# Optimization experiments

Hardware: AMD Instinct MI355X
Metric: run time of the kernel (lower is better)

The kernel has to match this reference:

```python
"""One layer of a hybrid autoregressive decoder trunk with a Griffin-style gated parallel merge.

x: (BATCH, SEQ, D_MODEL) float32 residual stream -> returns (BATCH, SEQ, D_MODEL).

Per layer:
  n = RMSNorm(h)
  ONE combined input projection n @ w_in, columns partitioned into
    [short-conv B | C | h] [NSA q] [k_cmp v_cmp] [k_sel v_sel] [k_win v_win] [NSA branch gates] [merge gate conv | merge gate attn]
  mixer A: y_a = W_conv_out( B * causal_depthwise_conv3( C * h ) )
  mixer B: native sparse attention (NoPE), GQA 16 q heads / 4 kv heads, three branches
           (compressed blocks, gathered top-k selected blocks, sliding window), each with its own K/V,
           combined per head by sigmoid gates, then W_attn_out
  merged: h = h + W_o( sigmoid(g_a) * y_a + sigmoid(g_b) * y_b )
  h = h + SwiGLU(RMSNorm(h))
Final RMSNorm.
"""
import jax, jax.numpy as jnp
from jax import lax
import numpy as np

D_MODEL = 1024
BATCH = 4
SEQ = 4096
DEPTH = 1

CONV_DIM = 512
CONV_WIDTH = 3
N_HEADS = 16
N_KV_HEADS = 4
HEAD_DIM = 64
GROUP = N_HEADS // N_KV_HEADS
CMP_LEN = 32
CMP_STRIDE = 16
CMP_HIDDEN = 256
SEL_LEN = 64
SEL_TOP = 16
WINDOW = 512
Q_BLOCK = 64
N_NSA_BRANCHES = 3
D_FF = -(-8 * D_MODEL // (3 * 256)) * 256
EPS = 1e-6

Q_COLS = N_HEADS * HEAD_DIM
KV_COLS = N_KV_HEADS * HEAD_DIM
IN_SIZES = (CONV_DIM, CONV_DIM, CONV_DIM, Q_COLS,
            KV_COLS, KV_COLS, KV_COLS, KV_COLS, KV_COLS, KV_COLS,
            N_NSA_BRANCHES * N_HEADS, D_MODEL, D_MODEL)
IN_COLS = sum(IN_SIZES)


def _split_points():
    pts, acc = [], 0
    for s in IN_SIZES[:-1]:
        acc += s
        pts.append(acc)
    return pts


def rmsnorm(x, g):
    xf = x.astype(jnp.float32)
    y = xf * lax.rsqrt(jnp.mean(xf * xf, axis=-1, keepdims=True) + EPS)
    return (y * g.astype(jnp.float32)).astype(x.dtype)


def masked_softmax(s, mask):
    s = jnp.where(mask, s.astype(jnp.float32), -jnp.inf)
    m = jnp.max(s, axis=-1, keepdims=True)
    m = jnp.where(jnp.isfinite(m), m, 0.0)
    e = jnp.exp(s - m)
    return e / jnp.maximum(jnp.sum(e, axis=-1, keepdims=True), 1e-30)


def short_conv_mixer(b_gate, c_gate, h_in, conv_w, w_out):
    S = h_in.shape[1]
    u = c_gate * h_in
    up = jnp.pad(u, ((0, 0), (CONV_WIDTH - 1, 0), (0, 0)))
    conv = sum(up[:, k:k + S, :] * conv_w[k] for k in range(CONV_WIDTH))
    return (b_gate * conv) @ w_out


def compress(kv, pos, w1, w2, n_cmp):
    B = kv.shape[0]
    idx = jnp.arange(n_cmp)[:, None] * CMP_STRIDE + jnp.arange(CMP_LEN)[None, :]
    blk = kv[:, idx] + pos[None, None, :, None, :]
    blk = blk.transpose(0, 3, 1, 2, 4).reshape(B, N_KV_HEADS, n_cmp, CMP_LEN * HEAD_DIM)
    return jax.nn.gelu(blk @ w1) @ w2


def overlap_matrix(n_cmp, n_sel):
    cs = np.arange(n_cmp)[:, None] * CMP_STRIDE
    ss = np.arange(n_sel)[None, :] * SEL_LEN
    ov = np.maximum(0, np.minimum(cs + CMP_LEN, ss + SEL_LEN) - np.maximum(cs, ss))
    return jnp.asarray(ov / CMP_LEN, dtype=jnp.float32)


def nsa_attention(q, k_cmp, v_cmp, k_sel, v_sel, k_win, v_win, overlap, n_top):
    B, _, _, S, _ = q.shape
    n_cmp = k_cmp.shape[2]
    n_sel = k_sel.shape[2]
    scale = HEAD_DIM ** -0.5
    cmp_end = jnp.arange(n_cmp) * CMP_STRIDE + CMP_LEN - 1
    blk_ids = jnp.arange(n_sel)
    bi = jnp.arange(B)[:, None, None]
    hi = jnp.arange(N_KV_HEADS)[None, :, None]

    def block(b):
        q0 = b * Q_BLOCK
        qb = lax.dynamic_slice_in_dim(q, q0, Q_BLOCK, axis=3)
        t = q0 + jnp.arange(Q_BLOCK)
        s = jnp.einsum('bhgqd,bhnd->bhgqn', qb, k_cmp) * scale
        p_cmp = masked_softmax(s, cmp_end[None, :] <= t[:, None])
        o_cmp = jnp.einsum('bhgqn,bhnd->bhgqd', p_cmp.astype(v_cmp.dtype), v_cmp)
        imp = jnp.einsum('bhgqn,nm->bhqm', p_cmp, overlap)
        cur = t // SEL_LEN
        forced = (blk_ids[None, :] == 0) | (blk_ids[None, :] == cur[:, None]) | (blk_ids[None, :] == cur[:, None] - 1)
        imp = jnp.where(forced, jnp.inf, imp)
        imp = jnp.where(blk_ids[None, :] * SEL_LEN <= t[:, None], imp, -jnp.inf)
        top_val, top_idx = lax.top_k(imp, n_top)
        blk_ok = top_val > -jnp.inf
        flat = top_idx.reshape(B, N_KV_HEADS, Q_BLOCK * n_top)
        ks = k_sel[bi, hi, flat].reshape(B, N_KV_HEADS, Q_BLOCK, n_top * SEL_LEN, HEAD_DIM)
        vs = v_sel[bi, hi, flat].reshape(B, N_KV_HEADS, Q_BLOCK, n_top * SEL_LEN, HEAD_DIM)
        kpos = top_idx[..., None] * SEL_LEN + jnp.arange(SEL_LEN)
        smask = (kpos <= t[None, None, :, None, None]) & blk_ok[..., None]
        smask = smask.reshape(B, N_KV_HEADS, Q_BLOCK, n_top * SEL_LEN)
        s = jnp.einsum('bhgqd,bhqkd->bhgqk', qb, ks) * scale
        p = masked_softmax(s, smask[:, :, None])
        o_sel = jnp.einsum('bhgqk,bhqkd->bhgqd', p.astype(vs.dtype), vs)
        kw = lax.dynamic_slice_in_dim(k_win, q0, Q_BLOCK + WINDOW, axis=2)
        vw = lax.dynamic_slice_in_dim(v_win, q0, Q_BLOCK + WINDOW, axis=2)
        wpos = q0 - WINDOW + jnp.arange(Q_BLOCK + WINDOW)
        diff = t[:, None] - wpos[None, :]
        wmask = (diff >= 0) & (diff < WINDOW) & (wpos[None, :] >= 0)
        s = jnp.einsum('bhgqd,bhkd->bhgqk', qb, kw) * scale
        p = masked_softmax(s, wmask)
        o_win = jnp.einsum('bhgqk,bhkd->bhgqd', p.astype(vw.dtype), vw)
        return jnp.stack([o_cmp, o_sel, o_win], axis=0)

    out = lax.map(block, jnp.arange(S // Q_BLOCK))
    out = out.transpose(1, 2, 0, 5, 3, 4, 6)
    return out.reshape(N_NSA_BRANCHES, B, S, N_HEADS, HEAD_DIM)


def setup_inputs(seed: int = 0) -> dict:
    key = jax.random.key(seed)
    ks = jax.random.split(key, 20)
    L = DEPTH
    nrm = lambda k, shape, fan_in: jax.random.normal(k, shape, jnp.float32) * (fan_in ** -0.5)
    gain = lambda k, shape: 1.0 + 0.05 * jax.random.normal(k, shape, jnp.float32)
    return {
        "x": jax.random.normal(ks[0], (BATCH, SEQ, D_MODEL), jnp.float32),
        "w_in": nrm(ks[1], (L, D_MODEL, IN_COLS), D_MODEL),
        "conv_w": nrm(ks[2], (L, CONV_WIDTH, CONV_DIM), CONV_WIDTH),
        "w_conv_out": nrm(ks[3], (L, CONV_DIM, D_MODEL), CONV_DIM),
        "cmp_pos_k": 0.1 * jax.random.normal(ks[4], (L, CMP_LEN, HEAD_DIM), jnp.float32),
        "cmp_w1_k": nrm(ks[5], (L, CMP_LEN * HEAD_DIM, CMP_HIDDEN), CMP_LEN * HEAD_DIM),
        "cmp_w2_k": nrm(ks[6], (L, CMP_HIDDEN, HEAD_DIM), CMP_HIDDEN),
        "cmp_pos_v": 0.1 * jax.random.normal(ks[7], (L, CMP_LEN, HEAD_DIM), jnp.float32),
        "cmp_w1_v": nrm(ks[8], (L, CMP_LEN * HEAD_DIM, CMP_HIDDEN), CMP_LEN * HEAD_DIM),
        "cmp_w2_v": nrm(ks[9], (L, CMP_HIDDEN, HEAD_DIM), CMP_HIDDEN),
        "w_attn_out": nrm(ks[10], (L, Q_COLS, D_MODEL), Q_COLS),
        "w_o": nrm(ks[11], (L, D_MODEL, D_MODEL), D_MODEL),
        "g_mix": gain(ks[12], (L, D_MODEL)),
        "g_ffn": gain(ks[13], (L, D_MODEL)),
        "w_gate": nrm(ks[14], (L, D_MODEL, D_FF), D_MODEL),
        "w_up": nrm(ks[15], (L, D_MODEL, D_FF), D_MODEL),
        "w_down": nrm(ks[16], (L, D_FF, D_MODEL), D_FF),
        "g_final": gain(ks[17], (D_MODEL,)),
    }


def reference(x, w_in, conv_w, w_conv_out, cmp_pos_k, cmp_w1_k, cmp_w2_k, cmp_pos_v, cmp_w1_v, cmp_w2_v,
              w_attn_out, w_o, g_mix, g_ffn, w_gate, w_up, w_down, g_final):
    B, S, _ = x.shape
    n_cmp = (S - CMP_LEN) // CMP_STRIDE + 1
    n_sel = S // SEL_LEN
    n_top = min(SEL_TOP, n_sel)
    overlap = overlap_matrix(n_cmp, n_sel)
    split_pts = _split_points()
    h = x
    for l in range(DEPTH):
        n = rmsnorm(h, g_mix[l])
        proj = n @ w_in[l]
        (b_gate, c_gate, h_conv, q, k_c, v_c, k_s, v_s, k_w, v_w,
         g_br, g_conv, g_attn) = jnp.split(proj, split_pts, axis=-1)
        y_conv = short_conv_mixer(b_gate, c_gate, h_conv, conv_w[l], w_conv_out[l])
        q = q.reshape(B, S, N_KV_HEADS, GROUP, HEAD_DIM).transpose(0, 2, 3, 1, 4)
        kvh = lambda t: t.reshape(B, S, N_KV_HEADS, HEAD_DIM)
        k_cmp = compress(kvh(k_c), cmp_pos_k[l], cmp_w1_k[l], cmp_w2_k[l], n_cmp)
        v_cmp = compress(kvh(v_c), cmp_pos_v[l], cmp_w1_v[l], cmp_w2_v[l], n_cmp)
        selb = lambda t: kvh(t).reshape(B, n_sel, SEL_LEN, N_KV_HEADS, HEAD_DIM).transpose(0, 3, 1, 2, 4)
        winp = lambda t: jnp.pad(kvh(t).transpose(0, 2, 1, 3), ((0, 0), (0, 0), (WINDOW, 0), (0, 0)))
        o_all = nsa_attention(q, k_cmp, v_cmp, selb(k_s), selb(v_s), winp(k_w), winp(v_w), overlap, n_top)
        br_gates = jax.nn.sigmoid(g_br).reshape(B, S, N_NSA_BRANCHES, N_HEADS)
        o = jnp.einsum('bsch,cbshd->bshd', br_gates, o_all).reshape(B, S, Q_COLS)
        y_attn = o @ w_attn_out[l]
        mix = jax.nn.sigmoid(g_conv) * y_conv + jax.nn.sigmoid(g_attn) * y_attn
        h = h + mix @ w_o[l]
        n = rmsnorm(h, g_ffn[l])
        h = h + (jax.nn.silu(n @ w_gate[l]) * (n @ w_up[l])) @ w_down[l]
    return rmsnorm(h, g_final)
```

## Files before the change

### kernel.hip

```cpp
#include <hip/hip_runtime.h>
#include <hip/hip_cooperative_groups.h>
#include <cstdio>
#include <cstdint>
namespace cg = cooperative_groups;

#define LAS __attribute__((address_space(3)))
typedef unsigned short bf16_t;
typedef short bf16x8 __attribute__((ext_vector_type(8)));
typedef short s16x4 __attribute__((ext_vector_type(4)));
typedef float f32x4 __attribute__((ext_vector_type(4)));
typedef float f32x16 __attribute__((ext_vector_type(16)));
typedef unsigned u32x4 __attribute__((ext_vector_type(4)));
typedef unsigned u32x2 __attribute__((ext_vector_type(2)));
typedef float f32x2_t __attribute__((ext_vector_type(2)));
typedef __bf16 bf16x2_t __attribute__((ext_vector_type(2)));

constexpr int MTOK = 16384, DM = 1024, SEQ = 4096, NB = 4;
constexpr int PP = 6400;
constexpr int INCOLS = 6192;
constexpr int C_B = 0, C_C = 512, C_H = 1024, C_Q = 1536, C_KC = 2560, C_VC = 2816, C_KS = 3072, C_VS = 3328, C_KW = 3584, C_VW = 3840,
              C_GBR = 4096, C_GCONV = 4144, C_GATTN = 5168;
constexpr int DFF = 2816;
constexpr float EPS = 1e-6f;
constexpr float LOG2E = 1.4426950408889634f;
constexpr float QSCALE = 0.125f * LOG2E;

constexpr size_t MiB = 1u << 20;
constexpr size_t WS_PART1 = 0;
constexpr size_t WS_PART2 = 1 * MiB;
constexpr size_t WS_BIAS = 2 * MiB;
constexpr size_t WS_BAR = 2 * MiB + 65536;
constexpr size_t WS_WIN = 3 * MiB;
constexpr size_t WS_WCONV = 16 * MiB;
constexpr size_t WS_WATTN = 17 * MiB;
constexpr size_t WS_WO = 19 * MiB;
constexpr size_t WS_WUP = 21 * MiB;
constexpr size_t WS_WDOWN = 32 * MiB;
constexpr size_t WS_W1 = 38 * MiB;
constexpr size_t WS_W2 = 40 * MiB;
constexpr size_t WS_HID = 41 * MiB;
constexpr size_t WS_KCMP = 45 * MiB;
constexpr size_t WS_PROJ = 46 * MiB;
constexpr size_t WS_H1F = 46 * MiB;
constexpr size_t WS_H1B = 110 * MiB;
constexpr size_t WS_ACT = 142 * MiB;
constexpr size_t WS_NEED = 246 * MiB;
constexpr size_t OUT_BC = 32 * MiB;

constexpr int LDS_BYTES = 147456;

__device__ __forceinline__ float bf2f(unsigned short v) { return __uint_as_float(((unsigned)v) << 16); }
__device__ __forceinline__ unsigned pk2(float lo, float hi) { f32x2_t v = {lo, hi}; bf16x2_t b = __builtin_convertvector(v, bf16x2_t); return __builtin_bit_cast(unsigned, b); }
__device__ __forceinline__ float ex2(float x) { return __builtin_amdgcn_exp2f(x); }
__device__ __forceinline__ float sigmoidf_(float x) { return __builtin_amdgcn_rcpf(1.0f + ex2(-x * LOG2E)); }
__device__ __forceinline__ float lo_bf(unsigned w) { return __uint_as_float(w << 16); }
__device__ __forceinline__ float hi_bf(unsigned w) { return __uint_as_float(w & 0xffff0000u); }

namespace pg8 {
constexpr int BM = 256, BK = 64, HALF = 128, HTB = HALF * BK * 2, STAGE_BYTES = 8 * HTB, NXCD = 8, WGM = 8;
__host__ __device__ __forceinline__ int lds_byte(int r, int c) { const int st = (r >> 4) * 2 + (c >> 5), rr = r & 15, cc = c & 31, ob = rr * 64 + cc * 2; return st * 1024 + (ob ^ (((ob >> 9) & 1) << 5)); }
__host__ __device__ __forceinline__ void stage_rc(int b, int& R, int& C) { const int st = b / 1024, sb = b % 1024, swz = sb ^ (((sb >> 9) & 1) << 5); R = (st >> 1) * 16 + swz / 64; C = (st & 1) * 32 + (swz % 64) / 2; }
__host__ __device__ __forceinline__ int perm32(int rho) { const int n = rho >> 4, i = rho & 15; return 8 * (i >> 2) + 4 * n + (i & 3); }

struct Unit { int pm, pn; };
struct Gemm { const bf16_t* A; const bf16_t* Bt; int M, N, K; int lda; int a_kstep; int amode; };

struct StaticOrder {
    int nM, nN, nwg, G, c;
    __host__ __device__ void init(int M, int N, int G_, int c_) { nM = M / BM; nN = N / BM; nwg = nM * nN; G = G_; c = c_; }
    __host__ __device__ bool next(int i, Unit& u) const {
        const long L = (long)i * G + c; if (L >= nwg) return false;
        int wgid = (int)L; { const int q = nwg / NXCD, r = nwg % NXCD, xcd = wgid % NXCD, off = wgid / NXCD; wgid = (xcd < r ? xcd * (q + 1) : r * (q + 1) + (xcd - r) * q) + off; }
        const int nig = WGM * nN, gid = wgid / nig, fm = gid * WGM, gsz = (nM - fm) < WGM ? (nM - fm) : WGM;
        u.pm = fm + ((wgid % nig) % gsz); u.pn = (wgid % nig) / gsz; return true;
    }
};

__device__ __forceinline__ const char* a_tile(const Gemm& g, const Unit& u) {
    if (g.amode == 1) return (const char*)g.A + ((size_t)(u.pm >> 2) * SEQ * PP + (size_t)u.pn * 256 + (size_t)(u.pm & 3) * 64) * 2;
    if (g.amode == 2) return (const char*)g.A + ((size_t)u.pn * 4096 * 256 + (size_t)u.pm * 256 * 256) * 2;
    return (const char*)g.A + (size_t)u.pm * 256 * (size_t)g.lda * 2;
}

template <class T, class = void> struct is_fused { static constexpr bool value = false; };
template <class T> struct is_fused<T, decltype((void)T::FUSED)> { static constexpr bool value = true; };
template <class Epi>
__device__ __forceinline__ void gemm_phase(LAS unsigned char* lds, const Gemm g, const StaticOrder& S, const Epi& E) {
#ifdef NO_GEMM
    return;
#endif
    int tid_ = threadIdx.x; asm volatile("" : "+v"(tid_));
    const int tid = tid_, wid = __builtin_amdgcn_readfirstlane(tid >> 6), lane = tid & 63, wr = wid >> 2, wc = wid & 3, fr = lane & 15, fq = lane >> 4;
    const int K = g.K, nt = K / BK;
    unsigned voffA[2], voffB[2];
#pragma unroll
    for (int i = 0; i < 2; ++i) { int R, C; stage_rc(tid * 16 + i * 8192, R, C); const int Rb = (R & ~31) + perm32(R & 31);
        voffA[i] = (unsigned)(R * g.lda + C) * 2u; voffB[i] = (unsigned)(Rb * K + C) * 2u; }
    const size_t kstepA = (size_t)g.a_kstep, kstepB = (size_t)(BK * 2);
    const size_t hstepA = (size_t)HALF * g.lda * 2, hstepB = (size_t)HALF * K * 2;
    const size_t tstepB = 2 * hstepB;
    const unsigned ldsw = (unsigned)wid * 1024u;
    const int aoff = lds_byte(wr * 64 + fr, fq * 8), boff = lds_byte(wc * 32 + fr, fq * 8);
// ... 60 lines not shown
    }
    PG8_WAIT_V(0);
    PG8_BAR;
    if constexpr (is_fused<Epi>::value) E.fused(acc, cur, wr, wc, fr, fq, lds, wid, lane);
#undef PG8_SA
#undef PG8_SB
#undef PG8_STAGE
#undef PG8_LDA
#undef PG8_LDB
#undef PG8_MMA
#undef PG8_WAIT_V
#undef PG8_WAIT_L
#undef PG8_BAR
#undef PG8_SCHED
}

typedef f32x4 Acc[2][2][4][2];
#define EPI_LOOP_BEGIN \
    _Pragma("unroll") for (int ai = 0; ai < 2; ++ai) _Pragma("unroll") for (int m = 0; m < 4; ++m) { const int row = u.pm * BM + wr * 64 + fr + ai * HALF + m * 16; \
    _Pragma("unroll") for (int bj = 0; bj < 2; ++bj) { const f32x4 v0 = acc[ai][bj][m][0], v1 = acc[ai][bj][m][1]; const int col = u.pn * BM + bj * HALF + wc * 32 + 8 * fq;
#define EPI_LOOP_END } }
__device__ __forceinline__ u32x4 pack8(const f32x4 a, const f32x4 b) { u32x4 w; w.x = pk2(a[0], a[1]); w.y = pk2(a[2], a[3]); w.z = pk2(b[0], b[1]); w.w = pk2(b[2], b[3]); return w; }

struct EpiProj { bf16_t* O; int ldc;
    __device__ __forceinline__ void operator()(const Acc& acc, const Unit& u, int wr, int wc, int fr, int fq) const {
        EPI_LOOP_BEGIN
            *(u32x4*)(O + (size_t)row * ldc + col) = pack8(v0, v1);
        EPI_LOOP_END
    } };
__device__ __forceinline__ float gelu_tanh(float x) {
    const float z = x * (1.0f + 0.044715f * x * x) * (2.0f * 0.7978845608028654f * LOG2E);
    return x * __builtin_amdgcn_rcpf(1.0f + ex2(-z));
}
struct EpiHid { bf16_t* O; const float* bias;
    __device__ __forceinline__ void operator()(const Acc& acc, const Unit& u, int wr, int wc, int fr, int fq) const {
        EPI_LOOP_BEGIN
            const int c = col - u.pn * BM; const float* bp = bias + u.pn * 256 + c;
            const f32x4 b0 = *(const f32x4*)bp, b1 = *(const f32x4*)(bp + 4);
            f32x4 a = v0 + b0, b = v1 + b1;
#pragma unroll
            for (int j = 0; j < 4; ++j) { a[j] = gelu_tanh(a[j]); b[j] = gelu_tanh(b[j]); }
            *(u32x4*)(O + (size_t)u.pn * 4096 * 256 + (size_t)row * 256 + c) = pack8(a, b);
        EPI_LOOP_END
    } };
struct EpiCmp { bf16_t* O;
    __device__ __forceinline__ void operator()(const Acc& acc, const Unit& u, int wr, int wc, int fr, int fq) const {
        EPI_LOOP_BEGIN
            const int c = col - u.pn * BM;
            if (c < 64) { u32x4 w = pack8(v0, v1); if ((row & 255) == 255) w = (u32x4){0u, 0u, 0u, 0u};
                *(u32x4*)(O + (size_t)u.pn * 4096 * 64 + (size_t)row * 64 + c) = w; }
        EPI_LOOP_END
// ... 256 lines not shown
__device__ __forceinline__ float hs_rowmax(const f32x16& p0, const f32x16& p1) {
    float a = hs_max3f(p0[0], p0[1], p1[0]), b = hs_max3f(p0[2], p0[3], p1[1]); a = hs_max3f(a, p1[2], p1[3]);
#pragma unroll
    for (int r = 4; r < 16; r += 4) { a = hs_max3f(a, p0[r], p0[r + 1]); b = hs_max3f(b, p0[r + 2], p0[r + 3]); a = hs_max3f(a, p1[r], p1[r + 1]); b = hs_max3f(b, p1[r + 2], p1[r + 3]); }
    const float m = hs_max2f(a, b);
    auto rr = __builtin_amdgcn_permlane32_swap(__float_as_uint(m), __float_as_uint(m), false, false);
    return hs_max2f(__uint_as_float(rr[0]), __uint_as_float(rr[1]));
}
__device__ __forceinline__ void hs_pv(f32x16* o, int vb, bf16x8 pa0, bf16x8 pa1, bf16x8 pa2, bf16x8 pa3) {
#pragma unroll
    for (int d0 = 0; d0 < 2; ++d0) { s16x4 lo[4], hi[4];
#pragma unroll
        for (int ks = 0; ks < 4; ++ks) {
            asm volatile("ds_read_b64_tr_b16 %0,%1 offset:%c2" : "=&v"(lo[ks]) : "v"(vb), "i"(d0 * 4096 + ks * 1024) : "memory");
            asm volatile("ds_read_b64_tr_b16 %0,%1 offset:%c2" : "=&v"(hi[ks]) : "v"(vb), "i"(d0 * 4096 + ks * 1024 + 512) : "memory"); }
        asm volatile("s_waitcnt lgkmcnt(0)" ::: "memory"); HS_SBAR();
#define HS_PK(k) (bf16x8){lo[k][0], lo[k][1], lo[k][2], lo[k][3], hi[k][0], hi[k][1], hi[k][2], hi[k][3]}
        o[d0] = MFMA32(pa0, HS_PK(0), o[d0]); o[d0] = MFMA32(pa1, HS_PK(1), o[d0]); o[d0] = MFMA32(pa2, HS_PK(2), o[d0]); o[d0] = MFMA32(pa3, HS_PK(3), o[d0]);
#undef HS_PK
    }
}
__device__ __forceinline__ void hs_pre_dma(char* shm, const bf16_t* ksb, int c0, int c1, int c2, int wid, int lane) {
    const unsigned lds0 = (unsigned)(uintptr_t)shm;
    const size_t koff = (size_t)lane * PP + wid * 8, voff = (size_t)(16 * (wid & 3) + (lane >> 2)) * PP + (wid >> 2) * 32 + (lane & 3) * 8 + (C_VS - C_KS);
    const unsigned kdst = lds0 + KB0 + wid * 1024, vdst = lds0 + VB0 + wid * 1024;
#define HS_SRC0(c) (ksb + (size_t)(((c) & 0x80) ? (C_KW - C_KS) : 0) + (size_t)(((c) == 0x7f) ? 0 : ((c) & 0x7f)) * 64 * PP)
    hs_glds16(HS_SRC0(c0) + koff, (unsigned)__builtin_amdgcn_readfirstlane(kdst));
    hs_glds16(HS_SRC0(c0) + voff, (unsigned)__builtin_amdgcn_readfirstlane(vdst));
    hs_glds16(HS_SRC0(c1) + koff, (unsigned)__builtin_amdgcn_readfirstlane(kdst + 8192));
    hs_glds16(HS_SRC0(c2) + koff, (unsigned)__builtin_amdgcn_readfirstlane(kdst + 16384));
#undef HS_SRC0
}
template <int THRL, bool DIS, bool PRE> __device__ __forceinline__ void run_branch(char* shm, const bf16x8* qr, const bf16_t* ksb, LAS const unsigned char* steps, const int NT,
                                                               const int qb, f32x16* o, float& l_out, const int wid, const int lane) {
    constexpr int SLOTB = 8192, NSLOT = 3;
    { unsigned long long p_ = (unsigned long long)ksb; asm volatile("" : "+s"(p_)); ksb = (const bf16_t*)p_; }
    const int r32 = lane & 31, hi = lane >> 5, tq = (wid & 1) * 32 + r32;
    const unsigned lds0 = (unsigned)(uintptr_t)shm;
    const unsigned long long mysel = *((LAS const unsigned long long*)((lds_cptr)shm + SELM) + tq);
    const int vcodes = (int)steps[lane];
    float* wsf = (float*)(shm + WSF) + wid * 32;
    const size_t koff = (size_t)lane * PP + wid * 8, voff = (size_t)(16 * (wid & 3) + (lane >> 2)) * PP + (wid >> 2) * 32 + (lane & 3) * 8 + (C_VS - C_KS);
    const unsigned kdst = lds0 + KB0 + wid * 1024, vdst = lds0 + VB0 + wid * 1024;
#define HS_CODE(t) ((int)__builtin_amdgcn_readlane(vcodes, (t)))
#define HS_SRC(c) (ksb + (size_t)(((c) & 0x80) ? (C_KW - C_KS) : 0) + (size_t)(((c) == 0x7f) ? 0 : ((c) & 0x7f)) * 64 * PP)
#define DMA_K(t, slot) do { const int c_ = HS_CODE(t); hs_glds16(HS_SRC(c_) + koff, (unsigned)__builtin_amdgcn_readfirstlane(kdst + (slot))); } while (0)
#define DMA_V(t, slot) do { const int c_ = HS_CODE(t); hs_glds16(HS_SRC(c_) + voff, (unsigned)__builtin_amdgcn_readfirstlane(vdst + (slot))); } while (0)
    const int vb0 = (int)(lds0 + VB0) + ((lane >> 4) & 1) * 32 + (lane & 3) * 8 + (4 * hi + ((lane & 15) >> 2)) * 64;
    const char* Kbase = shm + KB0; bf16x8 kf[8];
    const lds_cptr shm3 = (lds_cptr)shm; const lds_cptr kp0 = shm3 + KB0 + hi * 1024 + r32 * 16; const lds_cptr vp0 = shm3 + VB0 + ((lane >> 4) & 1) * 32 + (lane & 3) * 8 + (4 * hi + ((lane & 15) >> 2)) * 64;
    if (!PRE) { DMA_K(0, 0); DMA_V(0, 0); DMA_K(1, SLOTB); }
    float mhat = 0.f, l_reg = 0.f; f32x16 negm;
    { float z = 0.f; asm volatile("" : "+v"(z));
#pragma unroll
      for (int i = 0; i < 16; ++i) { o[0][i] = z; o[1][i] = z; negm[i] = z; } }
    asm volatile("" : "+v"(negm));
#define CMASK(P0, P1, t) do { const int c_ = HS_CODE(t); const bool isw_ = (c_ & 0x80) != 0; const int jj_ = c_ & 0x7f; \
        if (!DIS && c_ == 0x7f) { _Pragma("unroll") for (int r = 0; r < 16; ++r) { P0[r] = -INFINITY; P1[r] = -INFINITY; } } \
        int kind_ = 0; if (c_ != 0x7f) { if (jj_ == qb) kind_ = 1; else if (isw_ && jj_ == qb - 8) kind_ = 2; } \
        if (kind_) apply_mask(P0, P1, kind_ == 1 ? lowmask(tq + 1) : ~lowmask(tq + 1), hi); } while (0)
    bool resc = false;
#define START(P0, P1) do { const float rm = hs_rowmax(P0, P1); resc = false; \
        { const float dl = (rm > -INFINITY) ? rm : 0.f; mhat = hs_fadd(mhat, dl); \
          _Pragma("unroll") for (int r = 0; r < 16; ++r) { P0[r] = hs_fsub(P0[r], dl); P1[r] = hs_fsub(P1[r], dl); } \
          _Pragma("unroll") for (int r = 0; r < 16; ++r) negm[r] = -mhat; asm volatile("" : "+v"(negm)); } \
        _Pragma("unroll") for (int r = 0; r < 16; ++r) P0[r] = __builtin_amdgcn_exp2f(P0[r]); } while (0)
#define RESC() do { if (resc) { asm volatile("s_waitcnt lgkmcnt(0)" ::: "memory"); \
        _Pragma("unroll") for (int d_ = 0; d_ < 2; ++d_) _Pragma("unroll") for (int r = 0; r < 16; ++r) o[d_][r] *= wsf[crow(r, hi)]; } } while (0)
// ... 80 lines not shown
    { auto rr = __builtin_amdgcn_permlane32_swap(__float_as_uint(l_reg), __float_as_uint(l_reg), false, false); l_out = __uint_as_float(rr[0]) + __uint_as_float(rr[1]); }
    asm volatile("s_waitcnt lgkmcnt(0)\n\ts_barrier" ::: "memory");
#undef PKW
#undef PAF
#undef VFR
#undef PIN
#undef MX3
#undef GAPA
#undef GAPB
#undef EX
#undef VRD
#undef KRD
#undef STEP
#undef ENDW
#undef DMA_K
#undef DMA_V
#undef CMASK
#undef START
#undef RESC
#undef ROT
#undef HS_CODE
#undef HS_SRC
}
__device__ __forceinline__ void attn_unit(LAS unsigned char* lds, bf16_t* proj, const bf16_t* kcmp, const bf16_t* vcmp, int bh, int qb, int skipw) {
    int tid_ = threadIdx.x; asm volatile("" : "+v"(tid_));
    const int tid = tid_, lane = tid & 63, r = lane & 31, h = lane >> 5, wid = __builtin_amdgcn_readfirstlane(tid >> 6);
    const int b = bh >> 2, hk = bh & 3, g = wid >> 1, tq = (wid & 1) * 32 + r;
    const size_t row = (size_t)b * SEQ + (size_t)qb * 64 + tq;
    const int t = qb * 64 + tq;
    bf16_t* qp = proj + row * PP + C_Q + (hk * 4 + g) * 64;
    bf16x8 qreg[4];
#pragma unroll
    for (int d0 = 0; d0 < 4; ++d0) qreg[d0] = *(const bf16x8*)(qp + d0 * 16 + h * 8);
    const bf16x8* qr = qreg;
    float gate[3];
#pragma unroll
    for (int c = 0; c < 3; ++c) gate[c] = sigmoidf_(bf2f(proj[row * PP + C_GBR + c * 16 + hk * 4 + g]));
#ifdef GATE2X
    if (GATE2X & 1) gate[0] *= 2.f; if (GATE2X & 2) gate[1] *= 2.f; if (GATE2X & 4) gate[2] *= 2.f;
#endif
#ifdef GATEZ
    if (GATEZ & 1) gate[0] = 0.f; if (GATEZ & 2) gate[1] = 0.f; if (GATEZ & 4) gate[2] = 0.f;
#endif
    LAS float* wsf = (LAS float*)(lds + WSF) + wid * 32;
    LAS float* impw = (LAS float*)(lds + IMP) + (g * 64 + tq) * IMPW;
    const size_t krow = lane, kcol = wid * 8;
    const size_t vrow = 16 * (wid & 3) + (lane >> 2), vcol = 32 * (wid >> 2) + 8 * (lane & 3);
// ... 27 lines not shown
    __syncthreads();
    float carry = 0.f;
    float m1 = -1e30f, l1 = 0.f;
#pragma unroll 1
    for (int j = 0; j < 4; ++j) {
        const int cnt = nmax - 64 * j + 1; const unsigned long long allow = cnt <= 0 ? 0ull : lowmask(cnt);
        if (__all(allow == 0ull)) continue;
        tile_stats(m1, l1, CMP_KT(j), qr, allow, r, h);
    }
    l1 += __shfl_xor(l1, 32);
    const float invl = __builtin_amdgcn_rcpf(fmaxf(l1, 1e-30f));
#pragma unroll
    for (int i = 0; i < 16; ++i) { st.o0[i] = 0.f; st.o1[i] = 0.f; }
#pragma unroll 1
    for (int j = 0; j < 4; ++j) {
        const int cnt = nmax - 64 * j + 1; const unsigned long long allow = cnt <= 0 ? 0ull : lowmask(cnt);
        if (__all(allow == 0ull)) {
#pragma unroll
            for (int pos = 0; pos < 8; ++pos) impw[16 * j + 2 * pos + h] = (pos == 0 && h == 0) ? carry : 0.f;
            carry = 0.f; continue; }
        tile_exact(st.o0, st.o1, m1, invl, CMP_KT(j), CMP_VT(j), qr, allow, impw, carry, j, lane, r, h);
    }
    __syncthreads();
    hs_pre_dma((char*)lds, proj + (size_t)b * SEQ * PP + C_KS + hk * 64, 0, qb > 0 ? qb : 0x7f, qb > 1 ? qb - 1 : 0x7f, wid, lane);
#undef CMP_KT
#undef CMP_VT
    {
        unsigned long long wor = 0ull;
        const unsigned long long valid = lowmask(qb + 1);
        LAS const float* ib = (LAS const float*)(lds + IMP);
        unsigned key[8], T[8];
#pragma unroll
        for (int i = 0; i < 8; ++i) { const int q = wid * 8 + i;
            float v = ((ib[(0 * 64 + q) * IMPW + lane] + ib[(1 * 64 + q) * IMPW + lane]) + ib[(2 * 64 + q) * IMPW + lane]) + ib[(3 * 64 + q) * IMPW + lane];
            if (lane == 0 || lane == qb || lane == qb - 1) v = INFINITY;
            key[i] = (lane <= qb) ? __float_as_uint(fmaxf(v, 0.f)) : 0u; T[i] = 0u; }
        if (qb >= 16)
#pragma unroll 1
        for (int bb = 30; bb >= 0; --bb) {
#pragma unroll
            for (int i = 0; i < 8; ++i) { const unsigned cand = T[i] | (1u << bb);
                const int c = __popcll(__ballot(key[i] >= cand) & valid); T[i] = (c >= 16) ? cand : T[i]; }
        }
#pragma unroll
        for (int i = 0; i < 8; ++i) { const int q = wid * 8 + i;
            const unsigned long long gt = __ballot(key[i] > T[i]) & valid, eq = __ballot(key[i] == T[i]) & valid;
            const int need = 16 - __popcll(gt);
            const bool pick = ((eq >> lane) & 1ull) && (__popcll(eq & lowmask(lane)) < need);
            const unsigned long long msk = gt | __ballot(pick);
            if (lane == 0) *(LAS unsigned long long*)(lds + SELM + q * 8) = msk;
            wor |= msk; }
        if (lane == 0) *(LAS unsigned long long*)(lds + WMASK + wid * 8) = wor;
    }
    __syncthreads();
    unsigned long long un = 0ull;
#pragma unroll
    for (int w = 0; w < 8; ++w) un |= *(LAS const unsigned long long*)(lds + WMASK + w * 8);
    { const unsigned ulo = __builtin_amdgcn_readfirstlane((unsigned)un), uhi = __builtin_amdgcn_readfirstlane((unsigned)(un >> 32)); un = ((unsigned long long)uhi << 32) | ulo; }
    ACCUM_OUT(gate[0], true);
    {
        LAS unsigned char* steps = lds + STEPS + wid * 128;
        const int nsel = __popcll(un), j0w = qb >= 8 ? qb - 8 : 0, nwin = qb - j0w + 1;
        const int NTs = nsel < 4 ? 4 : nsel, NTw = nwin < 4 ? 4 : nwin;
        {
            const unsigned long long F = 1ull | (1ull << qb) | (qb > 0 ? (1ull << (qb - 1)) : 0ull), rest = un & ~F; const int nF = __popcll(F);
            if (lane == 0) { steps[0] = 0; if (qb > 0) steps[1] = (unsigned char)qb; if (qb > 1) steps[2] = (unsigned char)(qb - 1); }
            if ((rest >> lane) & 1ull) steps[nF + __popcll(rest & lowmask(lane))] = (unsigned char)lane;
        }
        if (lane >= nsel && lane < NTs) steps[lane] = (unsigned char)0x7f;
        if (lane < NTw) steps[64 + lane] = (unsigned char)(lane < nwin ? (0x80 | (j0w + lane)) : 0x7f);
        const bf16_t* ksb = proj + (size_t)b * SEQ * PP + C_KS + hk * 64;
        char* shm = (char*)lds;
        f32x16 ob[2]; float lt;
        run_branch<8, true, true>(shm, qr, ksb, steps, NTs, qb, ob, lt, wid, lane);
        {
            int t2 = threadIdx.x; asm volatile("" : "+v"(t2));
            const int lane2 = t2 & 63, r2 = lane2 & 31, h2 = lane2 >> 5, wid2 = __builtin_amdgcn_readfirstlane(t2 >> 6), g2 = wid2 >> 1, tq2 = (wid2 & 1) * 32 + r2;
            LAS float* wsf2 = (LAS float*)(lds + WSF) + wid2 * 32; LAS float* osl2 = (LAS float*)(lds + IMP + wid2 * (32 * IMPW * 4)) + lane2;
            const float g1 = sigmoidf_(bf2f(proj[((size_t)b * SEQ + (size_t)qb * 64 + tq2) * PP + C_GBR + 1 * 16 + hk * 4 + g2]));
            if (h2 == 0) wsf2[r2] = g1 * __builtin_amdgcn_rcpf(fmaxf(lt, 1e-30f));
#pragma unroll
            for (int i = 0; i < 16; ++i) { const float sc = wsf2[crow(i, h2)]; osl2[(i * 2) * 64] += ob[0][i] * sc; osl2[(i * 2 + 1) * 64] += ob[1][i] * sc; }
        }
        {
            int t3 = threadIdx.x; asm volatile("" : "+v"(t3));
            run_branch<8, false, false>(shm, qr, ksb, steps + 64, NTw, qb, ob, lt, __builtin_amdgcn_readfirstlane(t3 >> 6), t3 & 63);
        }
        st.o0 = ob[0]; st.o1 = ob[1]; st.l = lt;
    }
    {
        int t2 = threadIdx.x; asm volatile("" : "+v"(t2));
        const int lane2 = t2 & 63, r2 = lane2 & 31, h2 = lane2 >> 5, wid2 = __builtin_amdgcn_readfirstlane(t2 >> 6), g2 = wid2 >> 1, tq2 = (wid2 & 1) * 32 + r2;
        LAS float* wsf2 = (LAS float*)(lds + WSF) + wid2 * 32; LAS float* osl2 = (LAS float*)(lds + IMP + wid2 * (32 * IMPW * 4)) + lane2;
        const float g3 = sigmoidf_(bf2f(proj[((size_t)b * SEQ + (size_t)qb * 64 + tq2) * PP + C_GBR + 2 * 16 + hk * 4 + g2]));
// ... 97 lines not shown
}

struct Args {
    const float *x, *w_in, *conv_w, *w_conv_out, *pos_k, *w1_k, *w2_k, *pos_v, *w1_v, *w2_v, *w_attn_out, *w_o, *g_mix, *g_ffn, *w_gate, *w_up, *w_down, *g_final;
    float* out; unsigned char* ws; int probe; int pad;
};

__global__ void __launch_bounds__(512, 2) nsa_fwd(Args a) {
    extern __shared__ __attribute__((aligned(16))) unsigned char lds_raw[];
    LAS unsigned char* lds = (LAS unsigned char*)lds_raw;
    cg::grid_group grid = cg::this_grid();
    const int tid = threadIdx.x, lane = tid & 63, wave = __builtin_amdgcn_readfirstlane(tid >> 6);
    const int G = gridDim.x, bx = blockIdx.x;
    const int vcu = (G % 8 == 0) ? (bx % 8) * (G / 8) + bx / 8 : bx;
    unsigned char* ws = a.ws;
    volatile LAS unsigned* bst = (volatile LAS unsigned*)(lds + 143360);
    if (tid < 2) bst[tid] = 0u;
    __syncthreads();
    const XcdBarrier gbar = xcd_barrier_post((unsigned*)(ws + WS_BAR), bst);
#define SEAM() xcd_barrier(gbar)
    float* part1 = (float*)(ws + WS_PART1); float* part2 = (float*)(ws + WS_PART2); float* cbias = (float*)(ws + WS_BIAS);
    bf16_t* Win = (bf16_t*)(ws + WS_WIN); bf16_t* Wconv = (bf16_t*)(ws + WS_WCONV); bf16_t* Wattn = (bf16_t*)(ws + WS_WATTN); bf16_t* Wo = (bf16_t*)(ws + WS_WO);
    bf16_t* Wup = (bf16_t*)(ws + WS_WUP); bf16_t* Wdown = (bf16_t*)(ws + WS_WDOWN); bf16_t* W1 = (bf16_t*)(ws + WS_W1); bf16_t* W2 = (bf16_t*)(ws + WS_W2);
    bf16_t* hid = (bf16_t*)(ws + WS_HID); bf16_t* kcmp = (bf16_t*)(ws + WS_KCMP); bf16_t* proj = (bf16_t*)(ws + WS_PROJ);
    float* h1f = (float*)(ws + WS_H1F); bf16_t* h1b = (bf16_t*)(ws + WS_H1B); bf16_t* act = (bf16_t*)(ws + WS_ACT);
    bf16_t* nb = (bf16_t*)a.out; bf16_t* mix = (bf16_t*)a.out; bf16_t* bc = (bf16_t*)((unsigned char*)a.out + OUT_BC);

    {
        LAS float* scr = (LAS float*)(lds + wave * 16384);
        const int gw = vcu * 8 + wave, NGW = G * 8;
        constexpr int I_IN = 16 * 194, I_CONV = 8 * 32, I_ATT = 16 * 32, I_O = 16 * 32, I_G = 16 * 88, I_U = 16 * 88, I_D = 44 * 32, I_1 = 32 * 8, I_2 = 4 * 2;
        constexpr int NITEMS = I_IN + I_CONV + I_ATT + I_O + 2 * I_1 + 2 * I_2;
        for (int it = gw; it < NITEMS; it += NGW) {
            int q = it;
            if (q < I_IN) { const int kb = q / 194, nbk = q % 194, n0 = 32 * nbk; const float cs = (n0 >= C_Q && n0 < C_KC) ? QSCALE : 1.0f;
                transpose_item(a.w_in, 1024, INCOLS, Win, 1024, 64 * kb, n0, n0, a.g_mix, cs, scr, lane); continue; } q -= I_IN;
            if (q < I_CONV) { const int kb = q / 32, nbk = q % 32; transpose_item(a.w_conv_out, 512, 1024, Wconv, 512, 64 * kb, 32 * nbk, 32 * nbk, nullptr, 1.f, scr, lane); continue; } q -= I_CONV;
            if (q < I_ATT) { const int kb = q / 32, nbk = q % 32; transpose_item(a.w_attn_out, 1024, 1024, Wattn, 1024, 64 * kb, 32 * nbk, 32 * nbk, nullptr, 1.f, scr, lane); continue; } q -= I_ATT;
            if (q < I_O) { const int kb = q / 32, nbk = q % 32; transpose_item(a.w_o, 1024, 1024, Wo, 1024, 64 * kb, 32 * nbk, 32 * nbk, nullptr, 1.f, scr, lane); continue; } q -= I_O;
            if (q < I_1) { const int kb = q / 8, nbk = q % 8; transpose_item(a.w1_k, 2048, 256, W1, 2048, 64 * kb, 32 * nbk, 32 * nbk, nullptr, 1.f, scr, lane); continue; } q -= I_1;
            if (q < I_1) { const int kb = q / 8, nbk = q % 8; transpose_item(a.w1_v, 2048, 256, W1, 2048, 64 * kb, 32 * nbk, 256 + 32 * nbk, nullptr, 1.f, scr, lane); continue; } q -= I_1;
            if (q < I_2) { const int kb = q / 2, nbk = q % 2; transpose_item(a.w2_k, 256, 64, W2, 256, 64 * kb, 32 * nbk, 32 * nbk, nullptr, 1.f, scr, lane); continue; } q -= I_2;
            { const int kb = q / 2, nbk = q % 2; transpose_item(a.w2_v, 256, 64, W2, 256, 64 * kb, 32 * nbk, 256 + 32 * nbk, nullptr, 1.f, scr, lane); }
        }
        const int gt = vcu * 512 + tid, NGT = G * 512;
        for (int i = gt; i < 192 * 1024 / 8; i += NGT) *(u32x4*)(Win + (size_t)6208 * 1024 + (size_t)i * 8) = (u32x4){0u, 0u, 0u, 0u};
        for (int i = gt; i < 2 * 192 * 256 / 8; i += NGT) { const int half = i / (192 * 256 / 8), o = i % (192 * 256 / 8);
            *(u32x4*)(W2 + (size_t)(half * 256 + 64) * 256 + (size_t)o * 8) = (u32x4){0u, 0u, 0u, 0u}; }
        for (int m = gw; m < MTOK; m += NGW) {
            const f32x4* xr = (const f32x4*)(a.x + (size_t)m * DM) + lane; f32x4 v[4]; float s = 0.f;
#pragma unroll
            for (int j = 0; j < 4; ++j) { v[j] = xr[64 * j]; s += (v[j][0] * v[j][0] + v[j][1] * v[j][1]) + (v[j][2] * v[j][2] + v[j][3] * v[j][3]); }
            const float rstd = __builtin_amdgcn_rsqf(wave_sum(s) * (1.0f / DM) + EPS);
            u32x2* o8 = (u32x2*)(nb + (size_t)m * DM) + lane;
#pragma unroll
            for (int j = 0; j < 4; ++j) { u32x2 w; w.x = pk2(v[j][0] * rstd, v[j][1] * rstd); w.y = pk2(v[j][2] * rstd, v[j][3] * rstd); o8[64 * j] = w; }
        }
        if (bx < 2) {
            const float* pos = bx ? a.pos_v : a.pos_k; const float* w1 = bx ? a.w1_v : a.w1_k;
            const int j = tid & 255, part = tid >> 8; float s = 0.f;
            for (int k = part * 1024; k < part * 1024 + 1024; ++k) s += pos[k] * w1[(size_t)k * 256 + j];
            LAS float* red = (LAS float*)(lds + 8 * 16384);
            if (part == 1) red[j] = s;
            __syncthreads();
            if (part == 0) cbias[bx * 256 + j] = s + red[j];
        }
    }
    if (a.probe == 0x7fffffff) grid.sync();
    SEAM();
    {
        const int ncols1 = (G > 64) ? 6144 : PP;
        pg8::Gemm g{nb, Win, MTOK, ncols1, DM, DM, 128, 0}; pg8::StaticOrder S; S.init(MTOK, ncols1, G, bx);
        pg8::EpiProj E{proj, PP};
        pg8::gemm_phase(lds, g, S, E);
    }
    SEAM();
    {
        {
            pg8::Gemm g{proj + C_KC, W1, 4096, 512, 2048, 16 * PP, PP * 2, 1}; pg8::StaticOrder S; S.init(4096, 512, G, bx);
            pg8::EpiHid E{hid, cbias};
            pg8::gemm_phase(lds, g, S, E);
        }
        int wb = bx, wn = G; if (G > 64) { wb = bx - 32; wn = G - 32; }
        if (wb >= 0) {
            for (int it = wb * 512 + tid; it < MTOK * 64; it += wn * 512) {
                const int row = it >> 6, ch = (it & 63) * 8, t = row & (SEQ - 1);
                const bf16_t* pr = proj + (size_t)row * PP;
                float accv[8];
#pragma unroll
                for (int j = 0; j < 8; ++j) accv[j] = 0.f;
#pragma unroll
                for (int k = 0; k < 3; ++k) { const int dt = 2 - k;
                    if (t - dt >= 0) { const u32x4 cv = *(const u32x4*)(pr - (size_t)dt * PP + C_C + ch), hv = *(const u32x4*)(pr - (size_t)dt * PP + C_H + ch);
                        const f32x4 w0 = *(const f32x4*)(a.conv_w + k * 512 + ch), w1 = *(const f32x4*)(a.conv_w + k * 512 + ch + 4);
                        accv[0] += w0[0] * lo_bf(cv.x) * lo_bf(hv.x); accv[1] += w0[1] * hi_bf(cv.x) * hi_bf(hv.x); accv[2] += w0[2] * lo_bf(cv.y) * lo_bf(hv.y); accv[3] += w0[3] * hi_bf(cv.y) * hi_bf(hv.y);
                        accv[4] += w1[0] * lo_bf(cv.z) * lo_bf(hv.z); accv[5] += w1[1] * hi_bf(cv.z) * hi_bf(hv.z); accv[6] += w1[2] * lo_bf(cv.w) * lo_bf(hv.w); accv[7] += w1[3] * hi_bf(cv.w) * hi_bf(hv.w); } }
                const u32x4 bv = *(const u32x4*)(pr + C_B + ch);
                u32x4 o; o.x = pk2(accv[0] * lo_bf(bv.x), accv[1] * hi_bf(bv.x)); o.y = pk2(accv[2] * lo_bf(bv.y), accv[3] * hi_bf(bv.y));
                o.z = pk2(accv[4] * lo_bf(bv.z), accv[5] * hi_bf(bv.z)); o.w = pk2(accv[6] * lo_bf(bv.w), accv[7] * hi_bf(bv.w));
                *(u32x4*)(bc + (size_t)row * 512 + ch) = o;
            }
        }
        if (G > 64 && wb >= 0) {
            { pg8::Gemm g{nb, Win + (size_t)6144 * 1024, MTOK, 256, DM, DM, 128, 0}; pg8::StaticOrder S; S.init(MTOK, 256, wn, wb);
              pg8::EpiProj E{proj + 6144, PP}; pg8::gemm_phase(lds, g, S, E); }
            __syncthreads();
            LAS float* scr = (LAS float*)(lds + wave * 16384);
            constexpr int I_G = 16 * 88, I_U = 16 * 88, I_D = 44 * 32;
            for (int it = wb * 8 + wave; it < I_G + I_U + I_D; it += wn * 8) {
                int q = it;
                if (q < I_G) { const int kb = q / 88, nbk = q % 88, n0 = 32 * nbk; transpose_item(a.w_gate, 1024, DFF, Wup, 1024, 64 * kb, n0, (n0 / 128) * 256 + (n0 % 128), a.g_ffn, 1.f, scr, lane); continue; } q -= I_G;
                if (q < I_U) { const int kb = q / 88, nbk = q % 88, n0 = 32 * nbk; transpose_item(a.w_up, 1024, DFF, Wup, 1024, 64 * kb, n0, (n0 / 128) * 256 + 128 + (n0 % 128), a.g_ffn, 1.f, scr, lane); continue; } q -= I_U;
                { const int kb = q / 32, nbk = q % 32; transpose_item(a.w_down, DFF, 1024, Wdown, DFF, 64 * kb, 32 * nbk, 32 * nbk, nullptr, 1.f, scr, lane); }
            }
        }
    }
    {
        pg8::Gemm g{hid, W2, 4096, 512, 256, 256, 128, 2}; pg8::StaticOrder S; S.init(4096, 512, G, bx);
        pg8::EpiCmp E{kcmp};
        pg8::gemm_phase(lds, g, S, E);
    }
    SEAM();
    {
        for (int v = vcu; v < 256; v += G) {
            const int bh = v >> 4, s = v & 15;
#pragma unroll 1
            for (int i = 0; i < 4; ++i) { const int qb = (i == 0) ? 63 - s : (i == 1) ? 32 + s : (i == 2) ? 31 - s : s;
#if defined(PROBE_ATT2) || defined(PROBE_NOLD)
                att::attn_unit(lds, proj, kcmp, kcmp + 4096 * 64, bh, qb, a.probe);
#endif
                att::attn_unit(lds, proj, kcmp, kcmp + 4096 * 64, bh, qb, 0);
            }
        }
    }
    SEAM();
    {
        { pg8::Gemm g{bc, Wconv, MTOK, DM, 512, 512, 128, 0}; pg8::StaticOrder S; S.init(MTOK, DM, G, bx);
          pg8::EpiMix<0> E{mix, proj, C_GCONV}; pg8::gemm_phase(lds, g, S, E); }
        { pg8::Gemm g{proj + C_Q, Wattn, MTOK, DM, DM, PP, 128, 0}; pg8::StaticOrder S; S.init(MTOK, DM, G, bx);
          pg8::EpiMix<1> E{mix, proj, C_GATTN}; pg8::gemm_phase(lds, g, S, E); }
    }
    SEAM();
    {
        pg8::Gemm g{mix, Wo, MTOK, DM, DM, DM, 128, 0}; pg8::StaticOrder S; S.init(MTOK, DM, G, bx);
        pg8::EpiRes<1> E{a.x, h1f, h1b, part1}; pg8::gemm_phase(lds, g, S, E);
    }
    SEAM();
    {
        pg8::Gemm g{h1b, Wup, MTOK, 2 * DFF, DM, DM, 128, 0}; pg8::StaticOrder S; S.init(MTOK, 2 * DFF, G, bx);
        pg8::EpiUp E{act, part1}; pg8::gemm_phase(lds, g, S, E);
    }
    SEAM();
    if (G == 256) {
        pg8::Gemm g{act, Wdown, MTOK, DM, DFF, DFF, 128, 0}; pg8::StaticOrder S; S.init(MTOK, DM, G, bx);
// ... 48 lines not shown
```

Measured before the change: 1.101 ms.

## Store K/V projections in contiguous per-head tensors instead of the projection row buffer

The input-projection epilogue now writes the six K/V column groups into separate head-major [batch*kv_head, seq, 64] tensors, and the projection row stride shrinks to drop those columns. The compression GEMM and the sparse/window attention DMA read K/V from these contiguous tensors, so key rows are 128-byte contiguous instead of strided by the wide projection row. This is meant to improve memory coalescing and cache locality in the compression and attention phases. In exchange the epilogue gains a branch and scattered stores, and column offsets shift across several consumers.

After: 1.100 ms. About the same (-0.0%).

```diff
diff --git a/kernel.hip b/kernel.hip
--- a/kernel.hip
+++ b/kernel.hip
@@ -16,10 +16,12 @@
 typedef __bf16 bf16x2_t __attribute__((ext_vector_type(2)));
 
 constexpr int MTOK = 16384, DM = 1024, SEQ = 4096, NB = 4;
-constexpr int PP = 6400;
+constexpr int WPAD = 6400;
+constexpr int PP = 4864;
+constexpr int TENS = 16 * 4096 * 64;
 constexpr int INCOLS = 6192;
-constexpr int C_B = 0, C_C = 512, C_H = 1024, C_Q = 1536, C_KC = 2560, C_VC = 2816, C_KS = 3072, C_VS = 3328, C_KW = 3584, C_VW = 3840,
-              C_GBR = 4096, C_GCONV = 4144, C_GATTN = 5168;
+constexpr int C_B = 0, C_C = 512, C_H = 1024, C_Q = 1536, C_GBR = 2560, C_GCONV = 2608, C_GATTN = 3632;
+constexpr int WQ0 = 1536, WQ1 = 2560;
 constexpr int DFF = 2816;
 constexpr float EPS = 1e-6f;
 constexpr float LOG2E = 1.4426950408889634f;
@@ -41,6 +43,7 @@
 constexpr size_t WS_HID = 41 * MiB;
 constexpr size_t WS_KCMP = 45 * MiB;
 constexpr size_t WS_PROJ = 46 * MiB;
+constexpr size_t WS_KV = 198 * MiB;
 constexpr size_t WS_H1F = 46 * MiB;
 constexpr size_t WS_H1B = 110 * MiB;
 constexpr size_t WS_ACT = 142 * MiB;
@@ -77,7 +80,7 @@
 };
 
 __device__ __forceinline__ const char* a_tile(const Gemm& g, const Unit& u) {
-    if (g.amode == 1) return (const char*)g.A + ((size_t)(u.pm >> 2) * SEQ * PP + (size_t)u.pn * 256 + (size_t)(u.pm & 3) * 64) * 2;
+    if (g.amode == 1) return (const char*)g.A + ((size_t)u.pn * TENS + (size_t)u.pm * 4096 * 64) * 2;
     if (g.amode == 2) return (const char*)g.A + ((size_t)u.pn * 4096 * 256 + (size_t)u.pm * 256 * 256) * 2;
     return (const char*)g.A + (size_t)u.pm * 256 * (size_t)g.lda * 2;
 }
@@ -184,11 +187,20 @@
 #define EPI_LOOP_END } }
 __device__ __forceinline__ u32x4 pack8(const f32x4 a, const f32x4 b) { u32x4 w; w.x = pk2(a[0], a[1]); w.y = pk2(a[2], a[3]); w.z = pk2(b[0], b[1]); w.w = pk2(b[2], b[3]); return w; }
 
-struct EpiProj { bf16_t* O; int ldc;
+struct EpiProj { bf16_t* O; int ldc; bf16_t* kv;
     __device__ __forceinline__ void operator()(const Acc& acc, const Unit& u, int wr, int wc, int fr, int fq) const {
-        EPI_LOOP_BEGIN
-            *(u32x4*)(O + (size_t)row * ldc + col) = pack8(v0, v1);
-        EPI_LOOP_END
+        if (kv && u.pn >= 10 && u.pn < 16) {
+            bf16_t* base = kv + (size_t)(u.pn - 10) * TENS;
+            EPI_LOOP_BEGIN
+                const int c = col - u.pn * BM, hk = c >> 6, d = c & 63, bb = row >> 12, tt = row & 4095;
+                *(u32x4*)(base + ((size_t)(bb * 4 + hk) * 4096 + tt) * 64 + d) = pack8(v0, v1);
+            EPI_LOOP_END
+        } else {
+            const int shift = (kv && u.pn >= 16) ? 1536 : 0;
+            EPI_LOOP_BEGIN
+                *(u32x4*)(O + (size_t)row * ldc + col - shift) = pack8(v0, v1);
+            EPI_LOOP_END
+        }
     } };
 __device__ __forceinline__ float gelu_tanh(float x) {
     const float z = x * (1.0f + 0.044715f * x * x) * (2.0f * 0.7978845608028654f * LOG2E);
@@ -491,9 +503,9 @@
 }
 __device__ __forceinline__ void hs_pre_dma(char* shm, const bf16_t* ksb, int c0, int c1, int c2, int wid, int lane) {
     const unsigned lds0 = (unsigned)(uintptr_t)shm;
-    const size_t koff = (size_t)lane * PP + wid * 8, voff = (size_t)(16 * (wid & 3) + (lane >> 2)) * PP + (wid >> 2) * 32 + (lane & 3) * 8 + (C_VS - C_KS);
+    const size_t koff = (size_t)lane * 64 + wid * 8, voff = (size_t)(16 * (wid & 3) + (lane >> 2)) * 64 + (wid >> 2) * 32 + (lane & 3) * 8 + (size_t)TENS;
     const unsigned kdst = lds0 + KB0 + wid * 1024, vdst = lds0 + VB0 + wid * 1024;
-#define HS_SRC0(c) (ksb + (size_t)(((c) & 0x80) ? (C_KW - C_KS) : 0) + (size_t)(((c) == 0x7f) ? 0 : ((c) & 0x7f)) * 64 * PP)
+#define HS_SRC0(c) (ksb + (((c) & 0x80) ? (size_t)2 * TENS : (size_t)0) + (size_t)(((c) == 0x7f) ? 0 : ((c) & 0x7f)) * 4096)
     hs_glds16(HS_SRC0(c0) + koff, (unsigned)__builtin_amdgcn_readfirstlane(kdst));
     hs_glds16(HS_SRC0(c0) + voff, (unsigned)__builtin_amdgcn_readfirstlane(vdst));
     hs_glds16(HS_SRC0(c1) + koff, (unsigned)__builtin_amdgcn_readfirstlane(kdst + 8192));
@@ -509,10 +521,10 @@
     const unsigned long long mysel = *((LAS const unsigned long long*)((lds_cptr)shm + SELM) + tq);
     const int vcodes = (int)steps[lane];
     float* wsf = (float*)(shm + WSF) + wid * 32;
-    const size_t koff = (size_t)lane * PP + wid * 8, voff = (size_t)(16 * (wid & 3) + (lane >> 2)) * PP + (wid >> 2) * 32 + (lane & 3) * 8 + (C_VS - C_KS);
+    const size_t koff = (size_t)lane * 64 + wid * 8, voff = (size_t)(16 * (wid & 3) + (lane >> 2)) * 64 + (wid >> 2) * 32 + (lane & 3) * 8 + (size_t)TENS;
     const unsigned kdst = lds0 + KB0 + wid * 1024, vdst = lds0 + VB0 + wid * 1024;
 #define HS_CODE(t) ((int)__builtin_amdgcn_readlane(vcodes, (t)))
-#define HS_SRC(c) (ksb + (size_t)(((c) & 0x80) ? (C_KW - C_KS) : 0) + (size_t)(((c) == 0x7f) ? 0 : ((c) & 0x7f)) * 64 * PP)
+#define HS_SRC(c) (ksb + (((c) & 0x80) ? (size_t)2 * TENS : (size_t)0) + (size_t)(((c) == 0x7f) ? 0 : ((c) & 0x7f)) * 4096)
 #define DMA_K(t, slot) do { const int c_ = HS_CODE(t); hs_glds16(HS_SRC(c_) + koff, (unsigned)__builtin_amdgcn_readfirstlane(kdst + (slot))); } while (0)
 #define DMA_V(t, slot) do { const int c_ = HS_CODE(t); hs_glds16(HS_SRC(c_) + voff, (unsigned)__builtin_amdgcn_readfirstlane(vdst + (slot))); } while (0)
     const int vb0 = (int)(lds0 + VB0) + ((lane >> 4) & 1) * 32 + (lane & 3) * 8 + (4 * hi + ((lane & 15) >> 2)) * 64;
@@ -639,7 +651,7 @@
 #undef HS_CODE
 #undef HS_SRC
 }
-__device__ __forceinline__ void attn_unit(LAS unsigned char* lds, bf16_t* proj, const bf16_t* kcmp, const bf16_t* vcmp, int bh, int qb, int skipw) {
+__device__ __forceinline__ void attn_unit(LAS unsigned char* lds, bf16_t* proj, const bf16_t* kvb, const bf16_t* kcmp, const bf16_t* vcmp, int bh, int qb, int skipw) {
     int tid_ = threadIdx.x; asm volatile("" : "+v"(tid_));
     const int tid = tid_, lane = tid & 63, r = lane & 31, h = lane >> 5, wid = __builtin_amdgcn_readfirstlane(tid >> 6);
     const int b = bh >> 2, hk = bh & 3, g = wid >> 1, tq = (wid & 1) * 32 + r;
@@ -713,7 +725,7 @@
         tile_exact(st.o0, st.o1, m1, invl, CMP_KT(j), CMP_VT(j), qr, allow, impw, carry, j, lane, r, h);
     }
     __syncthreads();
-    hs_pre_dma((char*)lds, proj + (size_t)b * SEQ * PP + C_KS + hk * 64, 0, qb > 0 ? qb : 0x7f, qb > 1 ? qb - 1 : 0x7f, wid, lane);
+    hs_pre_dma((char*)lds, kvb + (size_t)2 * TENS + (size_t)bh * 4096 * 64, 0, qb > 0 ? qb : 0x7f, qb > 1 ? qb - 1 : 0x7f, wid, lane);
 #undef CMP_KT
 #undef CMP_VT
     {
@@ -760,7 +772,7 @@
         }
         if (lane >= nsel && lane < NTs) steps[lane] = (unsigned char)0x7f;
         if (lane < NTw) steps[64 + lane] = (unsigned char)(lane < nwin ? (0x80 | (j0w + lane)) : 0x7f);
-        const bf16_t* ksb = proj + (size_t)b * SEQ * PP + C_KS + hk * 64;
+        const bf16_t* ksb = kvb + (size_t)2 * TENS + (size_t)bh * 4096 * 64;
         char* shm = (char*)lds;
         f32x16 ob[2]; float lt;
         run_branch<8, true, true>(shm, qr, ksb, steps, NTs, qb, ob, lt, wid, lane);
@@ -904,7 +916,7 @@
     float* part1 = (float*)(ws + WS_PART1); float* part2 = (float*)(ws + WS_PART2); float* cbias = (float*)(ws + WS_BIAS);
     bf16_t* Win = (bf16_t*)(ws + WS_WIN); bf16_t* Wconv = (bf16_t*)(ws + WS_WCONV); bf16_t* Wattn = (bf16_t*)(ws + WS_WATTN); bf16_t* Wo = (bf16_t*)(ws + WS_WO);
     bf16_t* Wup = (bf16_t*)(ws + WS_WUP); bf16_t* Wdown = (bf16_t*)(ws + WS_WDOWN); bf16_t* W1 = (bf16_t*)(ws + WS_W1); bf16_t* W2 = (bf16_t*)(ws + WS_W2);
-    bf16_t* hid = (bf16_t*)(ws + WS_HID); bf16_t* kcmp = (bf16_t*)(ws + WS_KCMP); bf16_t* proj = (bf16_t*)(ws + WS_PROJ);
+    bf16_t* hid = (bf16_t*)(ws + WS_HID); bf16_t* kcmp = (bf16_t*)(ws + WS_KCMP); bf16_t* proj = (bf16_t*)(ws + WS_PROJ); bf16_t* kvbuf = (bf16_t*)(ws + WS_KV);
     float* h1f = (float*)(ws + WS_H1F); bf16_t* h1b = (bf16_t*)(ws + WS_H1B); bf16_t* act = (bf16_t*)(ws + WS_ACT);
     bf16_t* nb = (bf16_t*)a.out; bf16_t* mix = (bf16_t*)a.out; bf16_t* bc = (bf16_t*)((unsigned char*)a.out + OUT_BC);
 
@@ -915,7 +927,7 @@
         constexpr int NITEMS = I_IN + I_CONV + I_ATT + I_O + 2 * I_1 + 2 * I_2;
         for (int it = gw; it < NITEMS; it += NGW) {
             int q = it;
-            if (q < I_IN) { const int kb = q / 194, nbk = q % 194, n0 = 32 * nbk; const float cs = (n0 >= C_Q && n0 < C_KC) ? QSCALE : 1.0f;
+            if (q < I_IN) { const int kb = q / 194, nbk = q % 194, n0 = 32 * nbk; const float cs = (n0 >= WQ0 && n0 < WQ1) ? QSCALE : 1.0f;
                 transpose_item(a.w_in, 1024, INCOLS, Win, 1024, 64 * kb, n0, n0, a.g_mix, cs, scr, lane); continue; } q -= I_IN;
             if (q < I_CONV) { const int kb = q / 32, nbk = q % 32; transpose_item(a.w_conv_out, 512, 1024, Wconv, 512, 64 * kb, 32 * nbk, 32 * nbk, nullptr, 1.f, scr, lane); continue; } q -= I_CONV;
             if (q < I_ATT) { const int kb = q / 32, nbk = q % 32; transpose_item(a.w_attn_out, 1024, 1024, Wattn, 1024, 64 * kb, 32 * nbk, 32 * nbk, nullptr, 1.f, scr, lane); continue; } q -= I_ATT;
@@ -951,15 +963,15 @@
     if (a.probe == 0x7fffffff) grid.sync();
     SEAM();
     {
-        const int ncols1 = (G > 64) ? 6144 : PP;
+        const int ncols1 = (G > 64) ? 6144 : WPAD;
         pg8::Gemm g{nb, Win, MTOK, ncols1, DM, DM, 128, 0}; pg8::StaticOrder S; S.init(MTOK, ncols1, G, bx);
-        pg8::EpiProj E{proj, PP};
+        pg8::EpiProj E{proj, PP, kvbuf};
         pg8::gemm_phase(lds, g, S, E);
     }
     SEAM();
     {
         {
-            pg8::Gemm g{proj + C_KC, W1, 4096, 512, 2048, 16 * PP, PP * 2, 1}; pg8::StaticOrder S; S.init(4096, 512, G, bx);
+            pg8::Gemm g{kvbuf, W1, 4096, 512, 2048, 16 * 64, 128, 1}; pg8::StaticOrder S; S.init(4096, 512, G, bx);
             pg8::EpiHid E{hid, cbias};
             pg8::gemm_phase(lds, g, S, E);
         }
@@ -985,7 +997,7 @@
         }
         if (G > 64 && wb >= 0) {
             { pg8::Gemm g{nb, Win + (size_t)6144 * 1024, MTOK, 256, DM, DM, 128, 0}; pg8::StaticOrder S; S.init(MTOK, 256, wn, wb);
-              pg8::EpiProj E{proj + 6144, PP}; pg8::gemm_phase(lds, g, S, E); }
+              pg8::EpiProj E{proj + (6144 - 1536), PP, nullptr}; pg8::gemm_phase(lds, g, S, E); }
             __syncthreads();
             LAS float* scr = (LAS float*)(lds + wave * 16384);
             constexpr int I_G = 16 * 88, I_U = 16 * 88, I_D = 44 * 32;
@@ -1009,9 +1021,9 @@
 #pragma unroll 1
             for (int i = 0; i < 4; ++i) { const int qb = (i == 0) ? 63 - s : (i == 1) ? 32 + s : (i == 2) ? 31 - s : s;
 #if defined(PROBE_ATT2) || defined(PROBE_NOLD)
-                att::attn_unit(lds, proj, kcmp, kcmp + 4096 * 64, bh, qb, a.probe);
+                att::attn_unit(lds, proj, kvbuf, kcmp, kcmp + 4096 * 64, bh, qb, a.probe);
 #endif
-                att::attn_unit(lds, proj, kcmp, kcmp + 4096 * 64, bh, qb, 0);
+                att::attn_unit(lds, proj, kvbuf, kcmp, kcmp + 4096 * 64, bh, qb, 0);
             }
         }
     }
```
